# Kernel tuning notes

Measured on AMD Instinct MI355X. Metric: run time of the kernel, lower is better.

## Reference

```python
import math
import jax, jax.numpy as jnp
from jax import lax

D_MODEL = 2048
BATCH = 4
SEQ = 2048
DEPTH = 1
DEC_BATCH = 128
DEC_SEQ = 4
PAST_LEN = 16384

D_MIX = D_MODEL
D_POOL = D_MIX // 2
D_SSM = D_MIX - D_POOL
POOL_WINDOWS = (2, 4, 8, 16)
N_POOL_GROUPS = len(POOL_WINDOWS)
POOL_GROUP_DIM = D_POOL // N_POOL_GROUPS
POOL_BUF = max(POOL_WINDOWS) - 1
SSM_GROUP_CH = 16
N_SSM_GROUPS = D_SSM // SSM_GROUP_CH
SSM_STATE = 64
N_MEM = 256
N_XHEADS = 4
XHEAD_DIM = D_MODEL // N_XHEADS
D_FF = 5632
CONV_W = 3
CONV_BUF = CONV_W - 1
ALPHA = (2.0 * DEPTH) ** 0.25
BETA = (8.0 * DEPTH) ** -0.25
LN_EPS = 1e-5


def layer_norm(x, g, b):
    xf = x.astype(jnp.float32)
    mu = jnp.mean(xf, axis=-1, keepdims=True)
    var = jnp.mean(jnp.square(xf - mu), axis=-1, keepdims=True)
    y = (xf - mu) * lax.rsqrt(var + LN_EPS) * g.astype(jnp.float32) + b.astype(jnp.float32)
    return y.astype(x.dtype)


def pool_mixer(u, buf, pos0, w_pool, pool_scale):
    nb, t, _ = u.shape
    ext = jnp.concatenate([buf.astype(u.dtype), u], axis=1)
    cs = jnp.cumsum(ext.astype(jnp.float32), axis=1)
    cs = jnp.pad(cs, ((0, 0), (1, 0), (0, 0)))
    end = cs[:, POOL_BUF + 1:POOL_BUF + 1 + t]
    pos = pos0 + jnp.arange(t, dtype=jnp.int32)
    outs = []
    for g, w in enumerate(POOL_WINDOWS):
        sl = slice(g * POOL_GROUP_DIM, (g + 1) * POOL_GROUP_DIM)
        start = cs[:, POOL_BUF + 1 - w:POOL_BUF + 1 - w + t, sl]
        cnt = jnp.minimum(pos + 1, w).astype(jnp.float32)[None, :, None]
        outs.append((end[..., sl] - start) / cnt)
    pooled = jnp.concatenate(outs, axis=-1) - u.astype(jnp.float32)
    pooled = pooled.astype(u.dtype).reshape(nb, t, N_POOL_GROUPS, POOL_GROUP_DIM)
    mixed = jnp.einsum('btgc,gcd->btgd', pooled, w_pool).reshape(nb, t, D_POOL)
    return mixed * pool_scale, ext[:, -POOL_BUF:]


def _ssm_combine(e1, e2):
    a1, b1 = e1
    a2, b2 = e2
    return a1 * a2, a2 * b1 + b2


def ssm_mixer(u, h0_re, h0_im, lambda_re, lambda_im, log_step, b_re, b_im, c_re, c_im, d_skip, w_glu, b_glu):
    f32 = jnp.float32
    nb, t, _ = u.shape
    uf = u.astype(f32).reshape(nb, t, N_SSM_GROUPS, SSM_GROUP_CH)
    lam = lax.complex(lambda_re.astype(f32), lambda_im.astype(f32))
    dt = jnp.exp(log_step.astype(f32))[:, None]
    lam_bar = jnp.exp(lam * dt)
    b_bar = ((lam_bar - 1.0) / lam)[:, :, None] * lax.complex(b_re.astype(f32), b_im.astype(f32))
    c = lax.complex(c_re.astype(f32), c_im.astype(f32))
    bu = jnp.einsum('gnc,btgc->btgn', b_bar, uf.astype(jnp.complex64))
    h0 = lax.complex(h0_re.astype(f32), h0_im.astype(f32))
    bu = bu.at[:, 0].add(lam_bar[None] * h0)
    a = jnp.broadcast_to(lam_bar, bu.shape)
    _, h = lax.associative_scan(_ssm_combine, (a, bu), axis=1)
    y = jnp.real(jnp.einsum('gcn,btgn->btgc', c, h)) + d_skip.astype(f32).reshape(N_SSM_GROUPS, SSM_GROUP_CH) * uf
    z = jax.nn.gelu(y.reshape(nb, t, D_SSM)).astype(u.dtype)
    out = z * jax.nn.sigmoid(z @ w_glu + b_glu)
    h_last = h[:, -1]
    return out, jnp.real(h_last).astype(h0_re.dtype), jnp.imag(h_last).astype(h0_re.dtype)


def mem_kv(mem, w_k, w_v):
    nb = mem.shape[0]
    k = (mem @ w_k).reshape(nb, N_MEM, N_XHEADS, XHEAD_DIM)
    v = (mem @ w_v).reshape(nb, N_MEM, N_XHEADS, XHEAD_DIM)
    return k, v


def cross_attn(h, k, v, w_q, w_o):
    nb, t, _ = h.shape
    q = (h @ w_q).reshape(nb, t, N_XHEADS, XHEAD_DIM)
    s = jnp.einsum('bthd,bmhd->bhtm', q, k).astype(jnp.float32) * (XHEAD_DIM ** -0.5)
    p = jax.nn.softmax(s, axis=-1).astype(v.dtype)
    o = jnp.einsum('bhtm,bmhd->bthd', p, v).reshape(nb, t, N_XHEADS * XHEAD_DIM)
    return o @ w_o


def conv_ffn(h, buf, w_gate, w_up, conv_w, conv_b, w_down):
    t = h.shape[1]
    g = h @ w_gate
    ext = jnp.concatenate([buf.astype(g.dtype), g], axis=1)
    gc = conv_b + ext[:, 0:t] * conv_w[0]
    for k in range(1, CONV_W):
        gc = gc + ext[:, k:k + t] * conv_w[k]
    out = (jax.nn.silu(gc) * (h @ w_up)) @ w_down
    return out, ext[:, -CONV_BUF:]


def layer(x, mk, mv, pool_buf, pos0, h0_re, h0_im, conv_buf,
          w_in, w_pool, pool_scale, lambda_re, lambda_im, log_step, b_re, b_im, c_re, c_im,
          d_skip, w_glu, b_glu, w_out, ln1_g, ln1_b, w_q, w_o, ln2_g, ln2_b,
          w_gate, w_up, conv_w, conv_b, w_down, ln3_g, ln3_b):
    u = x @ w_in
    a_out, new_pool = pool_mixer(u[..., :D_POOL], pool_buf, pos0, w_pool, pool_scale)
    b_out, new_re, new_im = ssm_mixer(u[..., D_POOL:], h0_re, h0_im, lambda_re, lambda_im, log_step,
                                      b_re, b_im, c_re, c_im, d_skip, w_glu, b_glu)
    mix = jnp.concatenate([a_out, b_out], axis=-1) @ w_out
    h = layer_norm(ALPHA * x + mix, ln1_g, ln1_b)
    h = layer_norm(ALPHA * h + cross_attn(h, mk, mv, w_q, w_o), ln2_g, ln2_b)
    f, new_conv = conv_ffn(h, conv_buf, w_gate, w_up, conv_w, conv_b, w_down)
    y = layer_norm(ALPHA * h + f, ln3_g, ln3_b)
    return y, new_pool, new_re, new_im, new_conv


def setup_inputs(seed: int = 0) -> dict:
    key = jax.random.key(seed)
    ks = iter(jax.random.split(key, 48))
    f32 = jnp.float32
    L, G, N, C = DEPTH, N_SSM_GROUPS, SSM_STATE, SSM_GROUP_CH

    def nrm(shape, scale):
        return jax.random.normal(next(ks), shape, f32) * scale

    def gain(shape):
        return 1.0 + nrm(shape, 0.05)

    x_prompt = nrm((BATCH, SEQ, D_MODEL), 1.0)
    x_sample = nrm((DEC_BATCH, DEC_SEQ, D_MODEL), 1.0)
    mem_prompt = nrm((BATCH, N_MEM, D_MODEL), 1.0)
    state_pool = nrm((L, DEC_BATCH, POOL_BUF, D_POOL), 1.0)
    state_ssm_re = nrm((L, DEC_BATCH, G, N), 0.2)
    state_ssm_im = nrm((L, DEC_BATCH, G, N), 0.2)
    state_conv = nrm((L, DEC_BATCH, CONV_BUF, D_FF), 1.0)
    cache_mem_k = nrm((L, DEC_BATCH, N_MEM, N_XHEADS, XHEAD_DIM), 1.0)
    cache_mem_v = nrm((L, DEC_BATCH, N_MEM, N_XHEADS, XHEAD_DIM), BETA)

    w_in = nrm((L, D_MODEL, D_MIX), D_MODEL ** -0.5)
    w_pool = nrm((L, N_POOL_GROUPS, POOL_GROUP_DIM, POOL_GROUP_DIM), POOL_GROUP_DIM ** -0.5)
    pool_scale = gain((L, D_POOL))
    lambda_re = -0.5 + nrm((L, G, N), 0.01)
    lambda_im = math.pi * jnp.broadcast_to(jnp.arange(N, dtype=f32), (L, G, N)) + nrm((L, G, N), 0.01)
    log_step = jax.random.uniform(next(ks), (L, G), f32, math.log(1e-3), math.log(1e-1))
    b_re = nrm((L, G, N, C), (2.0 * C) ** -0.5)
    b_im = nrm((L, G, N, C), (2.0 * C) ** -0.5)
    c_re = nrm((L, G, C, N), (2.0 * N) ** -0.5)
    c_im = nrm((L, G, C, N), (2.0 * N) ** -0.5)
    d_skip = nrm((L, D_SSM), 1.0)
    w_glu = nrm((L, D_SSM, D_SSM), D_SSM ** -0.5)
    b_glu = nrm((L, D_SSM), 0.01)
    w_out = nrm((L, D_MIX, D_MODEL), BETA * D_MIX ** -0.5)
    ln1_g = gain((L, D_MODEL))
    ln1_b = nrm((L, D_MODEL), 0.01)
    w_q = nrm((L, D_MODEL, N_XHEADS * XHEAD_DIM), D_MODEL ** -0.5)
    w_k = nrm((L, D_MODEL, N_XHEADS * XHEAD_DIM), D_MODEL ** -0.5)
    w_v = nrm((L, D_MODEL, N_XHEADS * XHEAD_DIM), BETA * D_MODEL ** -0.5)
    w_o = nrm((L, N_XHEADS * XHEAD_DIM, D_MODEL), BETA * D_MODEL ** -0.5)
    ln2_g = gain((L, D_MODEL))
    ln2_b = nrm((L, D_MODEL), 0.01)
    w_gate = nrm((L, D_MODEL, D_FF), D_MODEL ** -0.5)
    w_up = nrm((L, D_MODEL, D_FF), D_MODEL ** -0.5)
    conv_w = nrm((L, CONV_W, D_FF), CONV_W ** -0.5)
    conv_b = nrm((L, D_FF), 0.01)
    w_down = nrm((L, D_FF, D_MODEL), BETA * D_FF ** -0.5)
    ln3_g = gain((L, D_MODEL))
    ln3_b = nrm((L, D_MODEL), 0.01)
    return {
        "x_prompt": x_prompt, "x_sample": x_sample, "mem_prompt": mem_prompt,
        "state_pool": state_pool, "state_ssm_re": state_ssm_re, "state_ssm_im": state_ssm_im,
        "state_conv": state_conv, "cache_mem_k": cache_mem_k, "cache_mem_v": cache_mem_v,
        "w_in": w_in, "w_pool": w_pool, "pool_scale": pool_scale,
        "lambda_re": lambda_re, "lambda_im": lambda_im, "log_step": log_step,
        "b_re": b_re, "b_im": b_im, "c_re": c_re, "c_im": c_im, "d_skip": d_skip,
        "w_glu": w_glu, "b_glu": b_glu, "w_out": w_out, "ln1_g": ln1_g, "ln1_b": ln1_b,
        "w_q": w_q, "w_k": w_k, "w_v": w_v, "w_o": w_o, "ln2_g": ln2_g, "ln2_b": ln2_b,
        "w_gate": w_gate, "w_up": w_up, "conv_w": conv_w, "conv_b": conv_b, "w_down": w_down,
        "ln3_g": ln3_g, "ln3_b": ln3_b,
    }


def reference(x_prompt, x_sample, mem_prompt, state_pool, state_ssm_re, state_ssm_im, state_conv,
              cache_mem_k, cache_mem_v, w_in, w_pool, pool_scale, lambda_re, lambda_im, log_step,
              b_re, b_im, c_re, c_im, d_skip, w_glu, b_glu, w_out, ln1_g, ln1_b,
              w_q, w_k, w_v, w_o, ln2_g, ln2_b, w_gate, w_up, conv_w, conv_b, w_down, ln3_g, ln3_b):
    yp, ys = x_prompt, x_sample
    nbp = x_prompt.shape[0]
    p_pool, p_re, p_im, p_conv, p_mk, p_mv = [], [], [], [], [], []
    s_pool, s_re, s_im, s_conv = [], [], [], []
    for l in range(DEPTH):
        prm = dict(w_in=w_in[l], w_pool=w_pool[l], pool_scale=pool_scale[l],
                   lambda_re=lambda_re[l], lambda_im=lambda_im[l], log_step=log_step[l],
                   b_re=b_re[l], b_im=b_im[l], c_re=c_re[l], c_im=c_im[l], d_skip=d_skip[l],
                   w_glu=w_glu[l], b_glu=b_glu[l], w_out=w_out[l], ln1_g=ln1_g[l], ln1_b=ln1_b[l],
                   w_q=w_q[l], w_o=w_o[l], ln2_g=ln2_g[l], ln2_b=ln2_b[l],
                   w_gate=w_gate[l], w_up=w_up[l], conv_w=conv_w[l], conv_b=conv_b[l],
                   w_down=w_down[l], ln3_g=ln3_g[l], ln3_b=ln3_b[l])
        mk_p, mv_p = mem_kv(mem_prompt, w_k[l], w_v[l])
        zpool = jnp.zeros((nbp, POOL_BUF, D_POOL), x_prompt.dtype)
        zssm = jnp.zeros((nbp, N_SSM_GROUPS, SSM_STATE), state_ssm_re.dtype)
        zconv = jnp.zeros((nbp, CONV_BUF, D_FF), x_prompt.dtype)
        yp, pb, pre, pim, pc = layer(yp, mk_p, mv_p, zpool, 0, zssm, zssm, zconv, **prm)
        ys, sb, sre, sim, sc = layer(ys, cache_mem_k[l], cache_mem_v[l], state_pool[l], PAST_LEN,
                                     state_ssm_re[l], state_ssm_im[l], state_conv[l], **prm)
        p_pool.append(pb); p_re.append(pre); p_im.append(pim); p_conv.append(pc)
        p_mk.append(mk_p); p_mv.append(mv_p)
        s_pool.append(sb); s_re.append(sre); s_im.append(sim); s_conv.append(sc)
    return (yp, ys,
            jnp.stack(p_pool), jnp.stack(p_re), jnp.stack(p_im), jnp.stack(p_conv),
            jnp.stack(p_mk), jnp.stack(p_mv),
            jnp.stack(s_pool), jnp.stack(s_re), jnp.stack(s_im), jnp.stack(s_conv))
```

## Files before the change

kernel.hip:

```cpp
#include <hip/hip_runtime.h>
#include <hip/hip_cooperative_groups.h>
#include <cstdio>
#include <cstdint>
namespace cg = cooperative_groups;

#ifndef MK_PER_PHASE_LAUNCH
#define MK_PER_PHASE_LAUNCH 0
#endif

#define LAS __attribute__((address_space(3)))
typedef unsigned short bf16_t;
typedef short bf16x8 __attribute__((ext_vector_type(8)));
typedef float f32x4 __attribute__((ext_vector_type(4)));
typedef float f32x2 __attribute__((ext_vector_type(2)));
typedef unsigned u32x4 __attribute__((ext_vector_type(4)));
typedef unsigned u32x2 __attribute__((ext_vector_type(2)));

constexpr int DM = 2048, NB = 4, SEQ = 2048, DB = 128, DT = 4;
constexpr int MP = NB * SEQ, MS = DB * DT, MT = MP + MS;
constexpr int DPOOL = 1024, DSSM = 1024, PBUF = 15, NG = 64, NST = 64, CH = 16;
constexpr int NMEM = 256, NH = 4, HD = 512, DFF = 5632;
constexpr float ALPHA = 1.189207115002721f;
constexpr float LN_EPS = 1e-5f;
constexpr float QSCALE = 0.04419417382415922f;

constexpr size_t O_Y = 0;
constexpr size_t O_PPOOL = (size_t)MT * DM;
constexpr size_t O_PRE = O_PPOOL + (size_t)NB * PBUF * DPOOL;
constexpr size_t O_PIM = O_PRE + (size_t)NB * NG * NST;
constexpr size_t O_PCONV = O_PIM + (size_t)NB * NG * NST;
constexpr size_t O_PMK = O_PCONV + (size_t)NB * 2 * DFF;
constexpr size_t O_PMV = O_PMK + (size_t)NB * NMEM * DM;
constexpr size_t O_SPOOL = O_PMV + (size_t)NB * NMEM * DM;
constexpr size_t O_SRE = O_SPOOL + (size_t)DB * PBUF * DPOOL;
constexpr size_t O_SIM = O_SRE + (size_t)DB * NG * NST;
constexpr size_t O_SCONV = O_SIM + (size_t)DB * NG * NST;
constexpr size_t O_END = O_SCONV + (size_t)DB * 2 * DFF;

constexpr size_t MiB = 1u << 20;
constexpr size_t WS_WIN = 1 * MiB;
constexpr size_t WS_WKV = WS_WIN + 8 * MiB;
constexpr size_t WS_WPOOL = WS_WKV + 16 * MiB;
constexpr size_t WS_WGLU = WS_WPOOL + 1 * MiB;
constexpr size_t WS_WOUT = WS_WGLU + 2 * MiB;
constexpr size_t WS_WQ = WS_WOUT + 8 * MiB;
constexpr size_t WS_WO = WS_WQ + 8 * MiB;
constexpr size_t WS_WGU = WS_WO + 8 * MiB;
constexpr size_t WS_WDOWN = WS_WGU + 44 * MiB;
constexpr size_t WS_SSMT = WS_WDOWN + 22 * MiB;
constexpr size_t WS_XB = WS_SSMT + 1 * MiB;
constexpr size_t WS_MEMB = WS_XB + 34 * MiB;
constexpr size_t WS_U = WS_MEMB + 4 * MiB;
constexpr size_t WS_POOLED = WS_U + 68 * MiB;
constexpr size_t WS_Z = WS_POOLED + 17 * MiB;
constexpr size_t WS_MIX = WS_Z + 17 * MiB;
constexpr size_t WS_PRE = WS_MIX + 34 * MiB;
constexpr size_t WS_H1 = WS_PRE + 68 * MiB;
constexpr size_t WS_H2 = WS_H1 + 68 * MiB;
constexpr size_t WS_HB = WS_H2 + 68 * MiB;
constexpr size_t WS_Q = WS_HB + 34 * MiB;
constexpr size_t WS_KB = WS_Q + 34 * MiB;
constexpr size_t WS_VT = WS_KB + 8 * MiB;
constexpr size_t WS_S = WS_VT + 4 * MiB;
constexpr size_t WS_P = WS_S + 32 * MiB;
constexpr size_t WS_AO = WS_P + 16 * MiB;
constexpr size_t WS_GU = WS_AO + 34 * MiB;
constexpr size_t WS_ACT = WS_GU + 187 * MiB;
constexpr size_t WS_END = WS_ACT + 94 * MiB;
constexpr size_t ST_BOP = 0;
constexpr size_t ST_COP = 512 * 1024;
constexpr size_t ST_LAM = 768 * 1024;

constexpr int LDS_BYTES = 147456;

__device__ __forceinline__ unsigned f2bf(float f) { unsigned u = __builtin_bit_cast(unsigned, f); return (u + 0x7fffu + ((u >> 16) & 1u)) >> 16; }
__device__ __forceinline__ unsigned pk2(float lo, float hi) { return f2bf(lo) | (f2bf(hi) << 16); }
__device__ __forceinline__ float bf2f(unsigned h) { return __builtin_bit_cast(float, h << 16); }
__device__ __forceinline__ float wave_sum(float v) {
#pragma unroll
    for (int o = 1; o < 64; o <<= 1) v += __shfl_xor(v, o);
    return v;
}
__device__ __forceinline__ float wave_max(float v) {
#pragma unroll
    for (int o = 1; o < 64; o <<= 1) v = fmaxf(v, __shfl_xor(v, o));
    return v;
}

namespace pg8 {
constexpr int BM = 256, BK = 64, HALF = 128, HTB = HALF * BK * 2, STAGE_BYTES = 8 * HTB, NXCD = 8, WGM = 8;
__device__ __forceinline__ int lds_byte(int r, int c) { const int st = (r >> 4) * 2 + (c >> 5), rr = r & 15, cc = c & 31, ob = rr * 64 + cc * 2; return st * 1024 + (ob ^ (((ob >> 9) & 1) << 5)); }
__device__ __forceinline__ void stage_rc(int b, int& R, int& C) { const int st = b / 1024, sb = b % 1024, swz = sb ^ (((sb >> 9) & 1) << 5); R = (st >> 1) * 16 + swz / 64; C = (st & 1) * 32 + (swz % 64) / 2; }
__device__ __forceinline__ int perm32(int rho) { const int n = rho >> 4, i = rho & 15; return 8 * (i >> 2) + 4 * n + (i & 3); }

struct Unit { const char* a; const char* b; int row0, col0; };
struct Dims { int lda, ldb, K; };

struct GridSched {
    const char* A; const char* B; long a_pm, a_pn, b_pn; int nM, nN, nwg, G, c;
    __device__ __forceinline__ bool next(int i, Unit& u) const {
        const long L = (long)i * G + c; if (L >= nwg) return false;
        int wgid = (int)L; { const int q = nwg / NXCD, r = nwg % NXCD, xcd = wgid % NXCD, off = wgid / NXCD; wgid = (xcd < r ? xcd * (q + 1) : r * (q + 1) + (xcd - r) * q) + off; }
        const int nig = WGM * nN, gid = wgid / nig, fm = gid * WGM, gsz = (nM - fm) < WGM ? (nM - fm) : WGM;
        const int pm = fm + ((wgid % nig) % gsz), pn = (wgid % nig) / gsz;
        u.a = A + pm * a_pm + pn * a_pn; u.b = B + pn * b_pn; u.row0 = pm * BM; u.col0 = pn * BM; return true;
    }
};

template <class Epi, class Sched>
__device__ __forceinline__ void gemm_phase(LAS unsigned char* lds, const Dims g, const Sched& S, const Epi& E) {
    const int tid = threadIdx.x, wid = __builtin_amdgcn_readfirstlane(tid >> 6), lane = tid & 63, wr = wid >> 2, wc = wid & 3, fr = lane & 15, fq = lane >> 4;
    const int K = g.K, nt = K / BK;
    unsigned voffA[2], voffB[2];
#pragma unroll
    for (int i = 0; i < 2; ++i) { int R, C; stage_rc(tid * 16 + i * 8192, R, C); const int Rb = (R & ~31) + perm32(R & 31);
        voffA[i] = (unsigned)(R * g.lda + C) * 2u; voffB[i] = (unsigned)(Rb * g.ldb + C) * 2u; }
    const size_t kstep = (size_t)(BK * 2);
    const size_t hstepA = (size_t)HALF * g.lda * 2, hstepB = (size_t)HALF * g.ldb * 2;
    const unsigned ldsw = (unsigned)wid * 1024u;
    const int aoff = lds_byte(wr * 64 + fr, fq * 8), boff = lds_byte(wc * 32 + fr, fq * 8);
#define PG8_SA(b, h) (((b) * 2 + (h)) * HTB)
#define PG8_SB(b, h) ((4 + (b) * 2 + (h)) * HTB)
#define PG8_STAGE(bufoff, gbase, voff) do { _Pragma("unroll") for (int _i = 0; _i < 2; ++_i) \
        __builtin_amdgcn_global_load_lds((const unsigned*)((const char*)(gbase) + (voff)[_i]), (LAS unsigned*)(lds + (bufoff) + ldsw + _i * 8192), 16, 0, 0); } while (0)
#define PG8_LDA(dst, b, h) do { _Pragma("unroll") for (int m = 0; m < 4; ++m) _Pragma("unroll") for (int k = 0; k < 2; ++k) dst[m][k] = *(const LAS bf16x8*)(lds + PG8_SA(b, h) + aoff + m * 2048 + k * 1024); } while (0)
#define PG8_LDB(dst, b, h) do { _Pragma("unroll") for (int n = 0; n < 2; ++n) _Pragma("unroll") for (int k = 0; k < 2; ++k) dst[n][k] = *(const LAS bf16x8*)(lds + PG8_SB(b, h) + boff + n * 2048 + k * 1024); } while (0)
#define PG8_MMA(ai, bj, At, Bt) do { __builtin_amdgcn_s_setprio(1); _Pragma("unroll") for (int m = 0; m < 4; ++m) _Pragma("unroll") for (int n = 0; n < 2; ++n) _Pragma("unroll") for (int k = 0; k < 2; ++k) \
        acc[ai][bj][m][n] = __builtin_amdgcn_mfma_f32_16x16x32_bf16(Bt[n][k], At[m][k], acc[ai][bj][m][n], 0, 0, 0); __builtin_amdgcn_s_setprio(0); } while (0)
#define PG8_WAIT_V(n) asm volatile("s_waitcnt vmcnt(" #n ")" ::: "memory")
#define PG8_WAIT_L(n) asm volatile("s_waitcnt lgkmcnt(" #n ")" ::: "memory")
#define PG8_BAR __builtin_amdgcn_s_barrier()
#define PG8_SCHED __builtin_amdgcn_sched_barrier(0)
    Unit cur, nxt; int ui = 0;
    if (!S.next(0, cur)) return;
    f32x4 acc[2][2][4][2];
#pragma unroll
    for (int a = 0; a < 2; ++a)
#pragma unroll
        for (int b = 0; b < 2; ++b)
#pragma unroll
            for (int m = 0; m < 4; ++m)
#pragma unroll
                for (int n = 0; n < 2; ++n) acc[a][b][m][n] = (f32x4){0.f, 0.f, 0.f, 0.f};
    bf16x8 At[4][2], B0[2][2], B1[2][2];
    const char* cA = cur.a; const char* cB = cur.b;
    PG8_STAGE(PG8_SB(0, 0), cB, voffB); PG8_STAGE(PG8_SB(0, 1), cB + hstepB, voffB); PG8_STAGE(PG8_SA(0, 0), cA, voffA); PG8_STAGE(PG8_SA(0, 1), cA + hstepA, voffA);
    if (wr == 1) PG8_BAR;
    PG8_WAIT_V(2); PG8_BAR;
    PG8_STAGE(PG8_SB(1, 0), cB + kstep, voffB); PG8_STAGE(PG8_SA(1, 0), cA + kstep, voffA); PG8_STAGE(PG8_SB(1, 1), cB + hstepB + kstep, voffB);
    PG8_WAIT_V(6); PG8_BAR;
    for (;;) {
        const bool has_next = S.next(ui + 1, nxt);
        const char* nA = has_next ? nxt.a : cA; const char* nB = has_next ? nxt.b : cB;
        for (int t = 0; t < nt; t += 2) {
            const bool last = (t == nt - 2);
            const char* a1 = cA + (size_t)(t + 1) * kstep;
            const char* a2 = last ? nA : cA + (size_t)(t + 2) * kstep; const char* b2 = last ? nB : cB + (size_t)(t + 2) * kstep;
            const char* a3 = a2 + kstep; const char* b3 = b2 + kstep;
            PG8_LDB(B0, 0, 0); PG8_LDB(B1, 0, 1); PG8_SCHED; PG8_LDA(At, 0, 0); PG8_STAGE(PG8_SA(1, 1), a1 + hstepA, voffA);
            PG8_WAIT_V(8); PG8_WAIT_L(0); PG8_BAR; PG8_MMA(0, 0, At, B0); PG8_MMA(0, 1, At, B1); PG8_BAR; PG8_SCHED;
            PG8_LDA(At, 0, 1); PG8_STAGE(PG8_SB(0, 0), b2, voffB); PG8_STAGE(PG8_SB(0, 1), b2 + hstepB, voffB); PG8_STAGE(PG8_SA(0, 0), a2, voffA);
            PG8_WAIT_V(8); PG8_WAIT_L(0); PG8_BAR; PG8_MMA(1, 0, At, B0); PG8_MMA(1, 1, At, B1); PG8_BAR; PG8_SCHED;
            PG8_LDB(B0, 1, 0); PG8_LDB(B1, 1, 1); PG8_SCHED; PG8_LDA(At, 1, 0); PG8_STAGE(PG8_SA(0, 1), a2 + hstepA, voffA);
            PG8_WAIT_V(8); PG8_WAIT_L(0); PG8_BAR; PG8_MMA(0, 0, At, B0); PG8_MMA(0, 1, At, B1); PG8_BAR; PG8_SCHED;
            PG8_LDA(At, 1, 1); PG8_STAGE(PG8_SB(1, 0), b3, voffB); PG8_STAGE(PG8_SB(1, 1), b3 + hstepB, voffB); PG8_STAGE(PG8_SA(1, 0), a3, voffA);
            PG8_WAIT_V(8); PG8_WAIT_L(0); PG8_BAR; PG8_MMA(1, 0, At, B0); PG8_MMA(1, 1, At, B1); PG8_BAR; PG8_SCHED;
        }
        if (wr == 0) PG8_BAR;
        E(acc, cur, wr, wc, fr, fq);
        if (!has_next) break;
#pragma unroll
// ... 139 lines not shown
        u.row0 = z * SEQ + pm * 256; u.col0 = 0; return true;
    }
};
struct SchedPV {
    const char* P; const char* Vt; int G, c;
    __device__ __forceinline__ bool next(int i, Unit& u) const {
        const int L = i * G + c; if (L >= 256) return false;
        const int pn = L & 1, pm = (L >> 1) & 7, z = L >> 4, b = z >> 2, h = z & 3;
        u.a = P + ((size_t)(z * SEQ + pm * 256) * NMEM) * 2; u.b = Vt + ((size_t)(h * HD + pn * 256) * (NB * NMEM) + b * NMEM) * 2;
        u.row0 = b * SEQ + pm * 256; u.col0 = h * HD + pn * 256; return true;
    }
};
}

#define XB_TMO      128
#define XB_XCNT(j)  (256  + 64 * (j))
#define XB_XSUB(j)  (1280 + 64 * (j))
#define XB_XGEN(j)  (2304 + 64 * (j))
#define XB_TOP      3328
#define XB_TOPGEN   3392
#define XCD_BAR_WORDS 3456
#define XB_SPIN_CAP (1u << 18)

__device__ __forceinline__ unsigned xb_ld(unsigned* p)              { return __hip_atomic_load(p, __ATOMIC_RELAXED, __HIP_MEMORY_SCOPE_AGENT); }
__device__ __forceinline__ unsigned xb_add(unsigned* p, unsigned v) { return __hip_atomic_fetch_add(p, v, __ATOMIC_RELAXED, __HIP_MEMORY_SCOPE_AGENT); }
__device__ __forceinline__ unsigned xb_xcc_id() { return (unsigned)__builtin_amdgcn_s_getreg((3 << 11) | 20) & 0xFu; }
#define XB_SPIN(cond, bar) do { unsigned _sp = 0; while (cond) { __builtin_amdgcn_s_sleep(1); \
    if ((++_sp & 255u) == 0u) { if (xb_ld(&(bar)[XB_TMO])) break; if (_sp > XB_SPIN_CAP) { atomicAdd(&(bar)[XB_TMO], 1u); break; } } } } while (0)

struct XcdBarrier {
    unsigned* bar; unsigned x;
    volatile LAS unsigned* st;
};

__device__ __forceinline__ XcdBarrier xcd_barrier_post(unsigned* bar, volatile LAS unsigned* st) {
    XcdBarrier b; b.bar = bar; b.x = xb_xcc_id(); b.st = st;
    if (threadIdx.x == 0) (void)xb_add(&bar[XB_XCNT(b.x)], 1u);
    return b;
}
__device__ __forceinline__ void xcd_barrier_complete(unsigned* bar, unsigned x, unsigned& nloc, unsigned& nx) {
    const unsigned G = gridDim.x * gridDim.y * gridDim.z;
    unsigned sum, cnt, mine, sp = 0u;
    for (;;) {
        sum = 0u; cnt = 0u; mine = 0u;
#pragma unroll
        for (unsigned j = 0; j < 16; ++j) { const unsigned c = xb_ld(&bar[XB_XCNT(j)]); sum += c; cnt += (c > 0u) ? 1u : 0u; mine = (j == x) ? c : mine; }
        if (sum == G) break;
        __builtin_amdgcn_s_sleep(1);
        if ((++sp & 255u) == 0u) { if (xb_ld(&bar[XB_TMO])) break; if (sp > XB_SPIN_CAP) { atomicAdd(&bar[XB_TMO], 1u); break; } }
    }
    nloc = mine > 0u ? mine : 1u; nx = cnt > 0u ? cnt : 1u;
}

__device__ __forceinline__ void xcd_barrier(const XcdBarrier& b) {
    asm volatile("s_waitcnt vmcnt(0)" ::: "memory");
    __syncthreads();
    if (threadIdx.x == 0) {
        unsigned* bar = b.bar;
        __builtin_amdgcn_s_waitcnt(0);
        unsigned nloc = b.st[0], nx = b.st[1];
        if (nloc == 0u) { xcd_barrier_complete(bar, b.x, nloc, nx); b.st[0] = nloc; b.st[1] = nx; }
        const unsigned old = xb_add(&bar[XB_XSUB(b.x)], 1u);
        const unsigned gen = old / nloc;
        if (old + 1u == (gen + 1u) * nloc) {
            __builtin_amdgcn_fence(__ATOMIC_RELEASE, "agent");
            asm volatile("s_waitcnt vmcnt(0)" ::: "memory");
            const unsigned og = xb_add(&bar[XB_TOP], 1u);
            const unsigned tg = og / nx;
            if (og + 1u == (tg + 1u) * nx) xb_add(&bar[XB_TOPGEN], 1u);
            else XB_SPIN(xb_ld(&bar[XB_TOPGEN]) == tg, bar);
            __builtin_amdgcn_fence(__ATOMIC_ACQUIRE, "agent");
            xb_add(&bar[XB_XGEN(b.x)], 1u);
            asm volatile("s_waitcnt vmcnt(0)" ::: "memory");
        } else {
            XB_SPIN(xb_ld(&bar[XB_XGEN(b.x)]) == gen, bar);
            __builtin_amdgcn_fence(__ATOMIC_ACQUIRE, "agent");
            asm volatile("s_waitcnt vmcnt(0)" ::: "memory");
        }
    }
    __syncthreads();
}


struct Args { const float* in[38]; float* out; unsigned char* ws; int ph_lo, ph_hi; };
#define CAS __attribute__((address_space(4)))
typedef const CAS Args* ArgP;
__device__ __forceinline__ int lane_id() { int l = threadIdx.x & 63; asm volatile("" : "+v"(l)); return l; }
__device__ __forceinline__ int wave_id() { int t = threadIdx.x; asm volatile("" : "+v"(t)); return __builtin_amdgcn_readfirstlane(t >> 6); }
__device__ __forceinline__ ArgP argp() { ArgP p = (ArgP)__builtin_amdgcn_kernarg_segment_ptr(); asm volatile("" : "+s"(p)); return p; }

__device__ __forceinline__ void transpose_item(const float* W, int K, int N, bf16_t* WT, int row_off, LAS float* scr, int item, int lane) {
    const int nblk = N / 32, kb = item / nblk, nb = item % nblk, k0 = 64 * kb, n0 = 32 * nb;
#pragma unroll 8
    for (int i = 0; i < 32; ++i) { const int kk = 2 * i + (lane >> 5); scr[kk * 33 + (lane & 31)] = W[(size_t)(k0 + kk) * N + n0 + (lane & 31)]; }
    asm volatile("s_waitcnt lgkmcnt(0)" ::: "memory");
    const int c = lane & 7;
#pragma unroll
    for (int j = 0; j < 4; ++j) { const int n = (lane >> 3) + 8 * j; const LAS float* s = scr + (8 * c) * 33 + n;
        u32x4 o; o.x = pk2(s[0 * 33], s[1 * 33]); o.y = pk2(s[2 * 33], s[3 * 33]); o.z = pk2(s[4 * 33], s[5 * 33]); o.w = pk2(s[6 * 33], s[7 * 33]);
        *(u32x4*)(WT + (size_t)(row_off + n0 + n) * K + k0 + 8 * c) = o; }
    asm volatile("s_waitcnt lgkmcnt(0)" ::: "memory");
}

__device__ __forceinline__ void cvt_rows(const float* src, bf16_t* dst, size_t n8, size_t gtid, size_t nthr) {
    for (size_t i = gtid; i < n8; i += nthr) {
        const f32x4 a = *(const f32x4*)(src + i * 8), b = *(const f32x4*)(src + i * 8 + 4);
        u32x4 w; w.x = pk2(a[0], a[1]); w.y = pk2(a[2], a[3]); w.z = pk2(b[0], b[1]); w.w = pk2(b[2], b[3]);
        *(u32x4*)(dst + i * 8) = w;
    }
}

__device__ __forceinline__ void phase_prep(LAS unsigned char* lds) {
    const int lane = lane_id(), wave = wave_id();
    ArgP A = argp(); unsigned char* ws = A->ws;
    const int G = gridDim.x, gw = blockIdx.x * 8 + wave, NGW = G * 8;
    LAS float* scr = (LAS float*)(lds + wave * 16384);
    constexpr int I_SQ = 2048, I_POOL = 32, I_GLU = 512, I_FF = 5632;
    constexpr int NITEMS = 3 * I_FF + 6 * I_SQ + I_GLU + 4 * I_POOL;
    for (int it = gw; it < NITEMS; it += NGW) {
        int r = it;
        if (r < I_FF) { transpose_item(A->in[31], DM, DFF, (bf16_t*)(ws + WS_WGU), 0, scr, r, lane); continue; } r -= I_FF;
        if (r < I_FF) { transpose_item(A->in[32], DM, DFF, (bf16_t*)(ws + WS_WGU), DFF, scr, r, lane); continue; } r -= I_FF;
        if (r < I_FF) { transpose_item(A->in[35], DFF, DM, (bf16_t*)(ws + WS_WDOWN), 0, scr, r, lane); continue; } r -= I_FF;
        if (r < I_SQ) { transpose_item(A->in[9], DM, DM, (bf16_t*)(ws + WS_WIN), 0, scr, r, lane); continue; } r -= I_SQ;
        if (r < I_SQ) { transpose_item(A->in[26], DM, DM, (bf16_t*)(ws + WS_WKV), 0, scr, r, lane); continue; } r -= I_SQ;
        if (r < I_SQ) { transpose_item(A->in[27], DM, DM, (bf16_t*)(ws + WS_WKV), DM, scr, r, lane); continue; } r -= I_SQ;
        if (r < I_SQ) { transpose_item(A->in[22], DM, DM, (bf16_t*)(ws + WS_WOUT), 0, scr, r, lane); continue; } r -= I_SQ;
        if (r < I_SQ) { transpose_item(A->in[25], DM, DM, (bf16_t*)(ws + WS_WQ), 0, scr, r, lane); continue; } r -= I_SQ;
        if (r < I_SQ) { transpose_item(A->in[28], DM, DM, (bf16_t*)(ws + WS_WO), 0, scr, r, lane); continue; } r -= I_SQ;
        if (r < I_GLU) { transpose_item(A->in[20], DSSM, DSSM, (bf16_t*)(ws + WS_WGLU), 0, scr, r, lane); continue; } r -= I_GLU;
        { const int g = r / I_POOL; transpose_item(A->in[10] + (size_t)g * 65536, 256, 256, (bf16_t*)(ws + WS_WPOOL) + (size_t)g * 65536, 0, scr, r % I_POOL, lane); }
    }
    const size_t gtid = (size_t)blockIdx.x * 512 + threadIdx.x, nthr = (size_t)G * 512;
    cvt_rows(A->in[0], (bf16_t*)(ws + WS_XB), (size_t)MP * DM / 8, gtid, nthr);
    cvt_rows(A->in[1], (bf16_t*)(ws + WS_XB) + (size_t)MP * DM, (size_t)MS * DM / 8, gtid, nthr);
    cvt_rows(A->in[2], (bf16_t*)(ws + WS_MEMB), (size_t)NB * NMEM * DM / 8, gtid, nthr);
    const float* lre = A->in[12]; const float* lim = A->in[13]; const float* lstep = A->in[14];
    const float* bre = A->in[15]; const float* bim = A->in[16]; const float* cre = A->in[17]; const float* cim = A->in[18];
    unsigned char* st = ws + WS_SSMT;
    for (size_t i = gtid; i < (size_t)NG * NST; i += nthr) {
        const int g = (int)(i >> 6), n = (int)(i & 63);
        const float dt = expf(lstep[g]);
        const float ar = lre[i], ai = lim[i];
        const float er = expf(ar * dt); float sn, cs; sincosf(ai * dt, &sn, &cs);
        const float br = er * cs, bi = er * sn;
        ((float*)(st + ST_LAM))[2 * i] = br; ((float*)(st + ST_LAM))[2 * i + 1] = bi;
        const float nr = br - 1.f, ni = bi, den = ar * ar + ai * ai;
        const float fr_ = (nr * ar + ni * ai) / den, fi_ = (ni * ar - nr * ai) / den;
        float pr[16], pi[16];
#pragma unroll
        for (int c = 0; c < 16; ++c) { const float x = bre[i * 16 + c], y = bim[i * 16 + c]; pr[c] = fr_ * x - fi_ * y; pi[c] = fr_ * y + fi_ * x; }
        u32x4* bop = (u32x4*)(st + ST_BOP) + (size_t)g * 8 * 64;
        const int blk = n >> 4, l16 = n & 15;
        u32x4 w;
        w.x = pk2(pr[0], pr[1]); w.y = pk2(pr[2], pr[3]); w.z = pk2(pr[4], pr[5]); w.w = pk2(pr[6], pr[7]); bop[(blk) * 64 + 0 * 16 + l16] = w;
        w.x = pk2(pr[8], pr[9]); w.y = pk2(pr[10], pr[11]); w.z = pk2(pr[12], pr[13]); w.w = pk2(pr[14], pr[15]); bop[(blk) * 64 + 1 * 16 + l16] = w;
        w.x = pk2(pi[0], pi[1]); w.y = pk2(pi[2], pi[3]); w.z = pk2(pi[4], pi[5]); w.w = pk2(pi[6], pi[7]); bop[(4 + blk) * 64 + 0 * 16 + l16] = w;
        w.x = pk2(pi[8], pi[9]); w.y = pk2(pi[10], pi[11]); w.z = pk2(pi[12], pi[13]); w.w = pk2(pi[14], pi[15]); bop[(4 + blk) * 64 + 1 * 16 + l16] = w;
        const u32x4 zz = (u32x4){0u, 0u, 0u, 0u};
        bop[(blk) * 64 + 2 * 16 + l16] = zz; bop[(blk) * 64 + 3 * 16 + l16] = zz; bop[(4 + blk) * 64 + 2 * 16 + l16] = zz; bop[(4 + blk) * 64 + 3 * 16 + l16] = zz;
    }
    for (size_t i = gtid; i < (size_t)NG * 4 * 64; i += nthr) {
        const int L = (int)(i & 63), kk = (int)((i >> 6) & 3), g = (int)(i >> 8);
        const int c = L & 15, q = L >> 4, k0 = 32 * kk + 8 * q;
        float v[8];
#pragma unroll
        for (int e = 0; e < 8; ++e) { const int k = k0 + e; v[e] = (k < 64) ? cre[((size_t)g * 16 + c) * 64 + k] : -cim[((size_t)g * 16 + c) * 64 + (k - 64)]; }
        u32x4 w; w.x = pk2(v[0], v[1]); w.y = pk2(v[2], v[3]); w.z = pk2(v[4], v[5]); w.w = pk2(v[6], v[7]);
        ((u32x4*)(st + ST_COP))[i] = w;
    }
}
// ... 232 lines not shown
        for (int t = 0; t < 4; ++t) { o0[t] = (f32x4){0.f, 0.f, 0.f, 0.f}; o1[t] = (f32x4){0.f, 0.f, 0.f, 0.f}; }
        const float* vp = CV + ((size_t)(b * NMEM + wave * 32) * NH + h) * HD + 4 * lane;
#pragma unroll 8
        for (int kx = 0; kx < 32; ++kx) {
            const f32x4 v0 = __builtin_nontemporal_load((const f32x4*)(vp + (size_t)kx * NH * HD)), v1 = __builtin_nontemporal_load((const f32x4*)(vp + (size_t)kx * NH * HD + 256));
            const f32x4 p = *(LAS f32x4*)(sP + (wave * 32 + kx) * 4);
#pragma unroll
            for (int t = 0; t < 4; ++t) { o0[t] += v0 * p[t]; o1[t] += v1 * p[t]; }
        }
#pragma unroll
        for (int t = 0; t < 4; ++t) { *(LAS f32x4*)(sR + (wave * 4 + t) * 512 + 4 * lane) = o0[t]; *(LAS f32x4*)(sR + (wave * 4 + t) * 512 + 256 + 4 * lane) = o1[t]; }
        __syncthreads();
        {
            const int t = threadIdx.x >> 7, d4 = (threadIdx.x & 127) * 4;
            f32x4 s = (f32x4){0.f, 0.f, 0.f, 0.f};
#pragma unroll
            for (int w2 = 0; w2 < 8; ++w2) s += *(LAS f32x4*)(sR + (w2 * 4 + t) * 512 + d4);
            u32x2 pk; pk.x = pk2(s[0], s[1]); pk.y = pk2(s[2], s[3]);
            *(u32x2*)(AO + (size_t)(MP + b * 4 + t) * DM + h * HD + d4) = pk;
        }
        __syncthreads();
    }
}

__device__ __forceinline__ void phase_act() {
    ArgP A = argp();
    const bf16_t* GU = (const bf16_t*)(A->ws + WS_GU); bf16_t* ACT = (bf16_t*)(A->ws + WS_ACT);
    const float* cw = A->in[33]; const float* cb = A->in[34]; const float* sc = A->in[6];
    const size_t gtid = (size_t)blockIdx.x * 512 + threadIdx.x, nthr = (size_t)gridDim.x * 512;
    constexpr int FG = DFF / 8;
    for (size_t it = gtid; it < (size_t)MT * FG; it += nthr) {
        const int fg = (int)(it % FG), row = (int)(it / FG), f0 = fg * 8;
        float g0[8], g1[8], g2[8], up[8];
        { const u32x4 w = *(const u32x4*)(GU + (size_t)row * (2 * DFF) + f0);
          g2[0] = bf2f(w.x & 0xffffu); g2[1] = bf2f(w.x >> 16); g2[2] = bf2f(w.y & 0xffffu); g2[3] = bf2f(w.y >> 16); g2[4] = bf2f(w.z & 0xffffu); g2[5] = bf2f(w.z >> 16); g2[6] = bf2f(w.w & 0xffffu); g2[7] = bf2f(w.w >> 16); }
        { const u32x4 w = *(const u32x4*)(GU + (size_t)row * (2 * DFF) + DFF + f0);
          up[0] = bf2f(w.x & 0xffffu); up[1] = bf2f(w.x >> 16); up[2] = bf2f(w.y & 0xffffu); up[3] = bf2f(w.y >> 16); up[4] = bf2f(w.z & 0xffffu); up[5] = bf2f(w.z >> 16); up[6] = bf2f(w.w & 0xffffu); up[7] = bf2f(w.w >> 16); }
        int t; const float* sb = nullptr;
        if (row < MP) t = row & (SEQ - 1); else { const int r = row - MP; t = r & 3; sb = sc + (size_t)(r >> 2) * 2 * DFF + f0; }
#pragma unroll
        for (int d = 1; d <= 2; ++d) {
            float* gd = (d == 1) ? g1 : g0;
            if (t - d >= 0) { const u32x4 w = *(const u32x4*)(GU + (size_t)(row - d) * (2 * DFF) + f0);
                gd[0] = bf2f(w.x & 0xffffu); gd[1] = bf2f(w.x >> 16); gd[2] = bf2f(w.y & 0xffffu); gd[3] = bf2f(w.y >> 16); gd[4] = bf2f(w.z & 0xffffu); gd[5] = bf2f(w.z >> 16); gd[6] = bf2f(w.w & 0xffffu); gd[7] = bf2f(w.w >> 16); }
            else if (sb) { const float* p = sb + (size_t)(2 + t - d) * DFF; const f32x4 a = *(const f32x4*)p, b = *(const f32x4*)(p + 4);
                gd[0] = a[0]; gd[1] = a[1]; gd[2] = a[2]; gd[3] = a[3]; gd[4] = b[0]; gd[5] = b[1]; gd[6] = b[2]; gd[7] = b[3]; }
            else {
#pragma unroll
                for (int e = 0; e < 8; ++e) gd[e] = 0.f; }
        }
        float o[8];
#pragma unroll
        for (int e = 0; e < 8; ++e) {
            const float gc = cb[f0 + e] + g0[e] * cw[f0 + e] + g1[e] * cw[DFF + f0 + e] + g2[e] * cw[2 * DFF + f0 + e];
            o[e] = gc / (1.f + __expf(-gc)) * up[e];
        }
        u32x4 w; w.x = pk2(o[0], o[1]); w.y = pk2(o[2], o[3]); w.z = pk2(o[4], o[5]); w.w = pk2(o[6], o[7]);
        *(u32x4*)(ACT + (size_t)row * DFF + f0) = w;
    }
}

constexpr int N_PHASES = 16;
__global__ void __launch_bounds__(512, 2) fwd_megakernel(Args args) {
    extern __shared__ __attribute__((aligned(16))) unsigned char lds_raw[];
    LAS unsigned char* lds = (LAS unsigned char*)lds_raw;
    const int G = gridDim.x, c0 = blockIdx.x;
    unsigned char* const ws = argp()->ws;
    const int lo = argp()->ph_lo, hi = argp()->ph_hi;
#define out (argp()->out)
    cg::grid_group grid = cg::this_grid();
    if (threadIdx.x < 4) ((LAS unsigned*)(lds + LDS_BYTES - 16))[threadIdx.x] = 0u;
    __syncthreads();
    XcdBarrier bar = xcd_barrier_post((unsigned*)ws, (volatile LAS unsigned*)(lds + LDS_BYTES - 16));
    if (hi > N_PHASES) grid.sync();
#define IN(k) (lo <= (k) && (k) < hi)
#define SEAM(k) do { if (IN(k) && IN((k) + 1)) xcd_barrier(bar); } while (0)
    using namespace pg8;
    const bf16_t* XB = (const bf16_t*)(ws + WS_XB);

    if (IN(0)) { phase_prep(lds); }
    SEAM(0);
    if (IN(1)) {
        {
            GridSched S{(const char*)XB, (const char*)(ws + WS_WIN), (long)256 * DM * 2, 0, (long)256 * DM * 2, MT / 256, DM / 256, (MT / 256) * (DM / 256), G, c0};
            EpiStore E{(float*)(ws + WS_U), nullptr, DM, 0, 0, 1.f, nullptr};
            gemm_phase(lds, Dims{DM, DM, DM}, S, E);
        }
        {
            GridSched S{(const char*)(ws + WS_MEMB), (const char*)(ws + WS_WKV), (long)256 * DM * 2, 0, (long)256 * DM * 2, 4, 16, 64, G, (c0 + G - 16) % G};
            EpiStore E{out + O_PMK, (bf16_t*)(ws + WS_KB), DM, DM, (size_t)NB * NMEM * DM, 1.f, nullptr};
            gemm_phase(lds, Dims{DM, DM, DM}, S, E);
        }
        {
            GridSched S{(const char*)(ws + WS_WKV) + (size_t)DM * DM * 2, (const char*)(ws + WS_MEMB), (long)256 * DM * 2, 0, (long)256 * DM * 2, 8, 4, 32, G, (c0 + G - 80) % G};
            EpiStore E{nullptr, (bf16_t*)(ws + WS_VT), NB * NMEM, 0, 0, 1.f, nullptr};
            gemm_phase(lds, Dims{DM, DM, DM}, S, E);
        }
    }
    SEAM(1);
    if (IN(2)) { phase_pool(); phase_ssm(lds); }
    SEAM(2);
    if (IN(3)) {
        {
            GridSched S{(const char*)(ws + WS_POOLED), (const char*)(ws + WS_WPOOL), (long)256 * DPOOL * 2, (long)256 * 2, (long)256 * 256 * 2, MT / 256, 4, (MT / 256) * 4, G, c0};
            EpiStore E{nullptr, (bf16_t*)(ws + WS_MIX), DM, 0, 0, 1.f, argp()->in[11]};
            gemm_phase(lds, Dims{DPOOL, 256, 256}, S, E);
        }
        {
            GridSched S{(const char*)(ws + WS_Z), (const char*)(ws + WS_WGLU), (long)256 * DSSM * 2, 0, (long)256 * DSSM * 2, MT / 256, 4, (MT / 256) * 4, G, (c0 + G - 136) % G};
            EpiGlu E{(const bf16_t*)(ws + WS_Z), argp()->in[21], (bf16_t*)(ws + WS_MIX)};
            gemm_phase(lds, Dims{DSSM, DSSM, DSSM}, S, E);
        }
    }
    SEAM(3);
    if (IN(4)) {
        GridSched S{(const char*)(ws + WS_MIX), (const char*)(ws + WS_WOUT), (long)256 * DM * 2, 0, (long)256 * DM * 2, MT / 256, DM / 256, (MT / 256) * (DM / 256), G, c0};
        EpiResid E{argp()->in[0], argp()->in[1], (float*)(ws + WS_PRE)};
        gemm_phase(lds, Dims{DM, DM, DM}, S, E);
    }
    SEAM(4);
    if (IN(5)) { phase_ln<false>((const float*)(ws + WS_PRE), argp()->in[23], argp()->in[24], (float*)(ws + WS_H1), (bf16_t*)(ws + WS_HB)); }
    SEAM(5);
    if (IN(6)) {
        GridSched S{(const char*)(ws + WS_HB), (const char*)(ws + WS_WQ), (long)256 * DM * 2, 0, (long)256 * DM * 2, MT / 256, DM / 256, (MT / 256) * (DM / 256), G, c0};
        EpiStore E{nullptr, (bf16_t*)(ws + WS_Q), DM, 0, 0, QSCALE, nullptr};
        gemm_phase(lds, Dims{DM, DM, DM}, S, E);
    }
    SEAM(6);
    if (IN(7)) {
        {
            SchedS S{(const char*)(ws + WS_Q), (const char*)(ws + WS_KB), G, c0};
            EpiStore E{(float*)(ws + WS_S), nullptr, NMEM, 0, 0, 1.f, nullptr};
            gemm_phase(lds, Dims{DM, DM, HD}, S, E);
        }
        phase_attn_sample(lds);
    }
    SEAM(7);
    if (IN(8)) { phase_softmax((const float*)(ws + WS_S), (bf16_t*)(ws + WS_P)); }
    SEAM(8);
    if (IN(9)) {
        SchedPV S{(const char*)(ws + WS_P), (const char*)(ws + WS_VT), G, c0};
        EpiStore E{nullptr, (bf16_t*)(ws + WS_AO), DM, 0, 0, 1.f, nullptr};
        gemm_phase(lds, Dims{NMEM, NB * NMEM, NMEM}, S, E);
    }
    SEAM(9);
    if (IN(10)) {
        GridSched S{(const char*)(ws + WS_AO), (const char*)(ws + WS_WO), (long)256 * DM * 2, 0, (long)256 * DM * 2, MT / 256, DM / 256, (MT / 256) * (DM / 256), G, c0};
        EpiResid E{(const float*)(ws + WS_H1), (const float*)(ws + WS_H1) + (size_t)MP * DM, (float*)(ws + WS_PRE)};
        gemm_phase(lds, Dims{DM, DM, DM}, S, E);
    }
    SEAM(10);
    if (IN(11)) { phase_ln<false>((const float*)(ws + WS_PRE), argp()->in[29], argp()->in[30], (float*)(ws + WS_H2), (bf16_t*)(ws + WS_HB)); }
    SEAM(11);
    if (IN(12)) {
        GridSched S{(const char*)(ws + WS_HB), (const char*)(ws + WS_WGU), (long)256 * DM * 2, 0, (long)256 * DM * 2, MT / 256, 2 * DFF / 256, (MT / 256) * (2 * DFF / 256), G, c0};
        EpiGateUp E{(bf16_t*)(ws + WS_GU), out + O_PCONV, out + O_SCONV};
        gemm_phase(lds, Dims{DM, DM, DM}, S, E);
    }
    SEAM(12);
    if (IN(13)) { phase_act(); }
    SEAM(13);
    if (IN(14)) {
        GridSched S{(const char*)(ws + WS_ACT), (const char*)(ws + WS_WDOWN), (long)256 * DFF * 2, 0, (long)256 * DFF * 2, MT / 256, DM / 256, (MT / 256) * (DM / 256), G, c0};
        EpiResid E{(const float*)(ws + WS_H2), (const float*)(ws + WS_H2) + (size_t)MP * DM, (float*)(ws + WS_PRE)};
        gemm_phase(lds, Dims{DFF, DFF, DFF}, S, E);
    }
    SEAM(14);
    if (IN(15)) { phase_ln<true>((const float*)(ws + WS_PRE), argp()->in[36], argp()->in[37], out + O_Y, nullptr); }
#undef IN
#undef SEAM
#undef out
}

extern "C" void kernel_launch(void* const* d_in, const int* in_sizes, int n_in, void* d_out, int out_size, void* d_ws, size_t ws_size, hipStream_t stream) {
    static int grid = 0;
    if (grid == 0) {
        if (n_in != 38 || (size_t)out_size != O_END || ws_size < WS_END) { fprintf(stderr, "kernel_launch: unexpected shapes: n_in %d out %d (want %zu) ws %zu (want %zu)\n", n_in, out_size, (size_t)O_END, ws_size, (size_t)WS_END); grid = -1; return; }
        int dev = 0, cus = 0, per_cu = 0;
        hipGetDevice(&dev);
        hipDeviceGetAttribute(&cus, hipDeviceAttributeMultiprocessorCount, dev);
        if (hipFuncSetAttribute((const void*)fwd_megakernel, hipFuncAttributeMaxDynamicSharedMemorySize, LDS_BYTES) != hipSuccess) { fprintf(stderr, "kernel_launch: hipFuncSetAttribute failed\n"); grid = -1; return; }
        if (hipOccupancyMaxActiveBlocksPerMultiprocessor(&per_cu, (const void*)fwd_megakernel, 512, LDS_BYTES) != hipSuccess || per_cu < 1) { fprintf(stderr, "kernel_launch: occupancy query says %d\n", per_cu); per_cu = 1; }
        (void)hipGetLastError();
        grid = cus * (per_cu > 1 ? 1 : per_cu);
        fprintf(stderr, "kernel_launch: grid %d (cus %d, per_cu %d)\n", grid, cus, per_cu);
    }
    if (grid < 0) return;
    Args a{};
    for (int i = 0; i < 38; ++i) a.in[i] = (const float*)d_in[i];
    a.out = (float*)d_out; a.ws = (unsigned char*)d_ws;
#if MK_PER_PHASE_LAUNCH
    for (int p = 0; p < N_PHASES; ++p) {
        a.ph_lo = p; a.ph_hi = p + 1;
        hipLaunchKernelGGL(fwd_megakernel, dim3(grid), dim3(512), LDS_BYTES, stream, a);
    }
#else
    a.ph_lo = 0; a.ph_hi = N_PHASES;
    if (hipMemsetAsync(d_ws, 0, 16384, stream) != hipSuccess) { fprintf(stderr, "kernel_launch: memset failed\n"); return; }
    void* kargs[] = {&a};
    hipError_t e = hipLaunchCooperativeKernel((const void*)fwd_megakernel, dim3(grid), dim3(512), kargs, LDS_BYTES, stream);
    if (e != hipSuccess) fprintf(stderr, "kernel_launch: cooperative launch failed: %s (grid %d)\n", hipGetErrorString(e), grid);
#endif
}
```

Before: 1.693 ms.

## Split decode rows into split-K skinny GEMM and rebalance phase-1/phase-3 work

```diff
diff --git a/kernel.hip b/kernel.hip
--- a/kernel.hip
+++ b/kernel.hip
@@ -87,6 +87,9 @@
     return v;
 }
 
+__device__ __forceinline__ int lane_id() { int l = threadIdx.x & 63; asm volatile("" : "+v"(l)); return l; }
+__device__ __forceinline__ int wave_id() { int t = threadIdx.x; asm volatile("" : "+v"(t)); return __builtin_amdgcn_readfirstlane(t >> 6); }
+
 namespace pg8 {
 constexpr int BM = 256, BK = 64, HALF = 128, HTB = HALF * BK * 2, STAGE_BYTES = 8 * HTB, NXCD = 8, WGM = 8;
 __device__ __forceinline__ int lds_byte(int r, int c) { const int st = (r >> 4) * 2 + (c >> 5), rr = r & 15, cc = c & 31, ob = rr * 64 + cc * 2; return st * 1024 + (ob ^ (((ob >> 9) & 1) << 5)); }
@@ -392,11 +395,68 @@
 }
 
 
+constexpr int SK_LD = 68;
+template <class Epi>
+__device__ __forceinline__ void skinny_gemm(LAS unsigned char* lds, const bf16_t* A, int lda, const bf16_t* Bt, int ldb, int K, const Epi& E) {
+    const int tid = threadIdx.x, lane = lane_id(), wave = wave_id(), l16 = lane & 15, q = lane >> 4;
+    LAS float* red = (LAS float*)lds;
+    const int ks = K / 8;
+    for (int p = blockIdx.x; p < 256; p += gridDim.x) {
+        const int rb = p & 7, cb = p >> 3;
+        f32x4 acc[4][4];
+#pragma unroll
+        for (int i = 0; i < 4; ++i)
+#pragma unroll
+            for (int j = 0; j < 4; ++j) acc[i][j] = (f32x4){0.f, 0.f, 0.f, 0.f};
+        const bf16_t* ap = A + (size_t)(rb * 64 + l16) * lda + wave * ks + 8 * q;
+        const bf16_t* bp = Bt + (size_t)(cb * 64 + l16) * ldb + wave * ks + 8 * q;
+#pragma unroll 2
+        for (int k = 0; k < ks; k += 32) {
+            bf16x8 af[4], bfr[4];
+#pragma unroll
+            for (int i = 0; i < 4; ++i) af[i] = *(const bf16x8*)(ap + (size_t)(16 * i) * lda + k);
+#pragma unroll
+            for (int j = 0; j < 4; ++j) bfr[j] = *(const bf16x8*)(bp + (size_t)(16 * j) * ldb + k);
+#pragma unroll
+            for (int i = 0; i < 4; ++i)
+#pragma unroll
+                for (int j = 0; j < 4; ++j) acc[i][j] = __builtin_amdgcn_mfma_f32_16x16x32_bf16(bfr[j], af[i], acc[i][j], 0, 0, 0);
+        }
+#pragma unroll
+        for (int i = 0; i < 4; ++i)
+#pragma unroll
+            for (int j = 0; j < 4; ++j) *(LAS f32x4*)(red + (wave * 64 + 16 * i + l16) * SK_LD + 16 * j + 4 * q) = acc[i][j];
+        __syncthreads();
+        {
+            const int r = tid >> 3, c8 = (tid & 7) * 8;
+            f32x4 s0 = (f32x4){0.f, 0.f, 0.f, 0.f}, s1 = (f32x4){0.f, 0.f, 0.f, 0.f};
+#pragma unroll
+            for (int w = 0; w < 8; ++w) { s0 += *(LAS f32x4*)(red + (w * 64 + r) * SK_LD + c8); s1 += *(LAS f32x4*)(red + (w * 64 + r) * SK_LD + c8 + 4); }
+            E(s0, s1, rb * 64 + r, cb * 64 + c8);
+        }
+        __syncthreads();
+    }
+}
+struct SkStore {
+    float* F; bf16_t* Bo; float scale;
+    __device__ __forceinline__ void operator()(f32x4 v0, f32x4 v1, int row, int col) const {
+        v0 = v0 * scale; v1 = v1 * scale;
+        if (F) { *(f32x4*)(F + (size_t)row * DM + col) = v0; *(f32x4*)(F + (size_t)row * DM + col + 4) = v1; }
+        if (Bo) { u32x4 w; w.x = pk2(v0[0], v0[1]); w.y = pk2(v0[2], v0[3]); w.z = pk2(v1[0], v1[1]); w.w = pk2(v1[2], v1[3]); *(u32x4*)(Bo + (size_t)row * DM + col) = w; }
+    }
+};
+struct SkResid {
+    const float* res; float* O;
+    __device__ __forceinline__ void operator()(f32x4 v0, f32x4 v1, int row, int col) const {
+        const size_t off = (size_t)row * DM + col;
+        const f32x4 r0 = *(const f32x4*)(res + off), r1 = *(const f32x4*)(res + off + 4);
+        *(f32x4*)(O + off) = r0 * ALPHA + v0; *(f32x4*)(O + off + 4) = r1 * ALPHA + v1;
+    }
+};
+
 struct Args { const float* in[38]; float* out; unsigned char* ws; int ph_lo, ph_hi; };
 #define CAS __attribute__((address_space(4)))
 typedef const CAS Args* ArgP;
-__device__ __forceinline__ int lane_id() { int l = threadIdx.x & 63; asm volatile("" : "+v"(l)); return l; }
-__device__ __forceinline__ int wave_id() { int t = threadIdx.x; asm volatile("" : "+v"(t)); return __builtin_amdgcn_readfirstlane(t >> 6); }
 __device__ __forceinline__ ArgP argp() { ArgP p = (ArgP)__builtin_amdgcn_kernarg_segment_ptr(); asm volatile("" : "+s"(p)); return p; }
 
 __device__ __forceinline__ void transpose_item(const float* W, int K, int N, bf16_t* WT, int row_off, LAS float* scr, int item, int lane) {
@@ -795,49 +855,52 @@
     SEAM(0);
     if (IN(1)) {
         {
-            GridSched S{(const char*)XB, (const char*)(ws + WS_WIN), (long)256 * DM * 2, 0, (long)256 * DM * 2, MT / 256, DM / 256, (MT / 256) * (DM / 256), G, c0};
+            GridSched S{(const char*)XB, (const char*)(ws + WS_WIN), (long)256 * DM * 2, 0, (long)256 * DM * 2, MP / 256, DM / 256, (MP / 256) * (DM / 256), G, c0};
             EpiStore E{(float*)(ws + WS_U), nullptr, DM, 0, 0, 1.f, nullptr};
             gemm_phase(lds, Dims{DM, DM, DM}, S, E);
         }
-        {
-            GridSched S{(const char*)(ws + WS_MEMB), (const char*)(ws + WS_WKV), (long)256 * DM * 2, 0, (long)256 * DM * 2, 4, 16, 64, G, (c0 + G - 16) % G};
-            EpiStore E{out + O_PMK, (bf16_t*)(ws + WS_KB), DM, DM, (size_t)NB * NMEM * DM, 1.f, nullptr};
-            gemm_phase(lds, Dims{DM, DM, DM}, S, E);
-        }
-        {
-            GridSched S{(const char*)(ws + WS_WKV) + (size_t)DM * DM * 2, (const char*)(ws + WS_MEMB), (long)256 * DM * 2, 0, (long)256 * DM * 2, 8, 4, 32, G, (c0 + G - 80) % G};
-            EpiStore E{nullptr, (bf16_t*)(ws + WS_VT), NB * NMEM, 0, 0, 1.f, nullptr};
-            gemm_phase(lds, Dims{DM, DM, DM}, S, E);
-        }
+        skinny_gemm(lds, XB + (size_t)MP * DM, DM, (const bf16_t*)(ws + WS_WIN), DM, DM, SkStore{(float*)(ws + WS_U) + (size_t)MP * DM, nullptr, 1.f});
     }
     SEAM(1);
     if (IN(2)) { phase_pool(); phase_ssm(lds); }
     SEAM(2);
     if (IN(3)) {
         {
-            GridSched S{(const char*)(ws + WS_POOLED), (const char*)(ws + WS_WPOOL), (long)256 * DPOOL * 2, (long)256 * 2, (long)256 * 256 * 2, MT / 256, 4, (MT / 256) * 4, G, c0};
+            GridSched S{(const char*)(ws + WS_MEMB), (const char*)(ws + WS_WKV), (long)256 * DM * 2, 0, (long)256 * DM * 2, 4, 16, 64, G, c0};
+            EpiStore E{out + O_PMK, (bf16_t*)(ws + WS_KB), DM, DM, (size_t)NB * NMEM * DM, 1.f, nullptr};
+            gemm_phase(lds, Dims{DM, DM, DM}, S, E);
+        }
+        {
+            GridSched S{(const char*)(ws + WS_WKV) + (size_t)DM * DM * 2, (const char*)(ws + WS_MEMB), (long)256 * DM * 2, 0, (long)256 * DM * 2, 8, 4, 32, G, (c0 + G - 64) % G};
+            EpiStore E{nullptr, (bf16_t*)(ws + WS_VT), NB * NMEM, 0, 0, 1.f, nullptr};
+            gemm_phase(lds, Dims{DM, DM, DM}, S, E);
+        }
+        {
+            GridSched S{(const char*)(ws + WS_Z), (const char*)(ws + WS_WGLU), (long)256 * DSSM * 2, 0, (long)256 * DSSM * 2, MT / 256, 4, (MT / 256) * 4, G, (c0 + G - 96) % G};
+            EpiGlu E{(const bf16_t*)(ws + WS_Z), argp()->in[21], (bf16_t*)(ws + WS_MIX)};
+            gemm_phase(lds, Dims{DSSM, DSSM, DSSM}, S, E);
+        }
+        {
+            GridSched S{(const char*)(ws + WS_POOLED), (const char*)(ws + WS_WPOOL), (long)256 * DPOOL * 2, (long)256 * 2, (long)256 * 256 * 2, MT / 256, 4, (MT / 256) * 4, G, (c0 + G - 96) % G};
             EpiStore E{nullptr, (bf16_t*)(ws + WS_MIX), DM, 0, 0, 1.f, argp()->in[11]};
             gemm_phase(lds, Dims{DPOOL, 256, 256}, S, E);
         }
-        {
-            GridSched S{(const char*)(ws + WS_Z), (const char*)(ws + WS_WGLU), (long)256 * DSSM * 2, 0, (long)256 * DSSM * 2, MT / 256, 4, (MT / 256) * 4, G, (c0 + G - 136) % G};
-            EpiGlu E{(const bf16_t*)(ws + WS_Z), argp()->in[21], (bf16_t*)(ws + WS_MIX)};
-            gemm_phase(lds, Dims{DSSM, DSSM, DSSM}, S, E);
-        }
     }
     SEAM(3);
     if (IN(4)) {
-        GridSched S{(const char*)(ws + WS_MIX), (const char*)(ws + WS_WOUT), (long)256 * DM * 2, 0, (long)256 * DM * 2, MT / 256, DM / 256, (MT / 256) * (DM / 256), G, c0};
+        GridSched S{(const char*)(ws + WS_MIX), (const char*)(ws + WS_WOUT), (long)256 * DM * 2, 0, (long)256 * DM * 2, MP / 256, DM / 256, (MP / 256) * (DM / 256), G, c0};
         EpiResid E{argp()->in[0], argp()->in[1], (float*)(ws + WS_PRE)};
         gemm_phase(lds, Dims{DM, DM, DM}, S, E);
+        skinny_gemm(lds, (const bf16_t*)(ws + WS_MIX) + (size_t)MP * DM, DM, (const bf16_t*)(ws + WS_WOUT), DM, DM, SkResid{argp()->in[1], (float*)(ws + WS_PRE) + (size_t)MP * DM});
     }
     SEAM(4);
     if (IN(5)) { phase_ln<false>((const float*)(ws + WS_PRE), argp()->in[23], argp()->in[24], (float*)(ws + WS_H1), (bf16_t*)(ws + WS_HB)); }
     SEAM(5);
     if (IN(6)) {
-        GridSched S{(const char*)(ws + WS_HB), (const char*)(ws + WS_WQ), (long)256 * DM * 2, 0, (long)256 * DM * 2, MT / 256, DM / 256, (MT / 256) * (DM / 256), G, c0};
+        GridSched S{(const char*)(ws + WS_HB), (const char*)(ws + WS_WQ), (long)256 * DM * 2, 0, (long)256 * DM * 2, MP / 256, DM / 256, (MP / 256) * (DM / 256), G, c0};
         EpiStore E{nullptr, (bf16_t*)(ws + WS_Q), DM, 0, 0, QSCALE, nullptr};
         gemm_phase(lds, Dims{DM, DM, DM}, S, E);
+        skinny_gemm(lds, (const bf16_t*)(ws + WS_HB) + (size_t)MP * DM, DM, (const bf16_t*)(ws + WS_WQ), DM, DM, SkStore{nullptr, (bf16_t*)(ws + WS_Q) + (size_t)MP * DM, QSCALE});
     }
     SEAM(6);
     if (IN(7)) {
@@ -858,9 +921,10 @@
     }
     SEAM(9);
     if (IN(10)) {
-        GridSched S{(const char*)(ws + WS_AO), (const char*)(ws + WS_WO), (long)256 * DM * 2, 0, (long)256 * DM * 2, MT / 256, DM / 256, (MT / 256) * (DM / 256), G, c0};
+        GridSched S{(const char*)(ws + WS_AO), (const char*)(ws + WS_WO), (long)256 * DM * 2, 0, (long)256 * DM * 2, MP / 256, DM / 256, (MP / 256) * (DM / 256), G, c0};
         EpiResid E{(const float*)(ws + WS_H1), (const float*)(ws + WS_H1) + (size_t)MP * DM, (float*)(ws + WS_PRE)};
         gemm_phase(lds, Dims{DM, DM, DM}, S, E);
+        skinny_gemm(lds, (const bf16_t*)(ws + WS_AO) + (size_t)MP * DM, DM, (const bf16_t*)(ws + WS_WO), DM, DM, SkResid{(const float*)(ws + WS_H1) + (size_t)MP * DM, (float*)(ws + WS_PRE) + (size_t)MP * DM});
     }
     SEAM(10);
     if (IN(11)) { phase_ln<false>((const float*)(ws + WS_PRE), argp()->in[29], argp()->in[30], (float*)(ws + WS_H2), (bf16_t*)(ws + WS_HB)); }
@@ -874,9 +938,10 @@
     if (IN(13)) { phase_act(); }
     SEAM(13);
     if (IN(14)) {
-        GridSched S{(const char*)(ws + WS_ACT), (const char*)(ws + WS_WDOWN), (long)256 * DFF * 2, 0, (long)256 * DFF * 2, MT / 256, DM / 256, (MT / 256) * (DM / 256), G, c0};
+        GridSched S{(const char*)(ws + WS_ACT), (const char*)(ws + WS_WDOWN), (long)256 * DFF * 2, 0, (long)256 * DFF * 2, MP / 256, DM / 256, (MP / 256) * (DM / 256), G, c0};
         EpiResid E{(const float*)(ws + WS_H2), (const float*)(ws + WS_H2) + (size_t)MP * DM, (float*)(ws + WS_PRE)};
         gemm_phase(lds, Dims{DFF, DFF, DFF}, S, E);
+        skinny_gemm(lds, (const bf16_t*)(ws + WS_ACT) + (size_t)MP * DFF, DFF, (const bf16_t*)(ws + WS_WDOWN), DFF, DFF, SkResid{(const float*)(ws + WS_H2) + (size_t)MP * DM, (float*)(ws + WS_PRE) + (size_t)MP * DM});
     }
     SEAM(14);
     if (IN(15)) { phase_ln<true>((const float*)(ws + WS_PRE), argp()->in[36], argp()->in[37], out + O_Y, nullptr); }
```

Measured after the change: 1.555 ms. 8.2% less time.
